# Optimization experiments

Hardware: AMD Instinct MI355X
Metric: run time of the kernel (lower is better)

The kernel has to match this reference:

```python
import jax, jax.numpy as jnp
from jax import lax


D_MODEL = 1024
BATCH = 16
SEQ = 4096
DEPTH = 2
DEC_BATCH = 2
DEC_SEQ = 16384

GRID_W = 64
HEAD_DIM = 64
NA_HEADS = 8
RW_HEADS = 8
NA_WIDTH = NA_HEADS * HEAD_DIM
RW_WIDTH = RW_HEADS * HEAD_DIM
MIX_WIDTH = NA_WIDTH + RW_WIDTH
WIN_ROWS_MAX = 8
WIN_COLS = 16
DECAY_LORA = 64
AAA_LORA = 64
GATE_LORA = 128
N_DIR = 2
RW_COLS = 3 * RW_WIDTH + N_DIR * DECAY_LORA + N_DIR * AAA_LORA + GATE_LORA
PROJ_WIDTH = 3 * NA_WIDTH + RW_COLS
D_FF = 2816
PLE_DIM = 256
NORM_EPS = 1e-6
LNX_EPS = 64e-5
DECAY_SCALE = 0.606531


def rms_norm(x, g):
    xf = x.astype(jnp.float32)
    y = xf * lax.rsqrt(jnp.mean(xf * xf, axis=-1, keepdims=True) + NORM_EPS)
    return (y * g.astype(jnp.float32)).astype(x.dtype)


def swiglu(x, wg, wu, wd):
    return (jax.nn.silu(x @ wg) * (x @ wu)) @ wd


def centred_shift_delta(u):
    prev = jnp.pad(u[:, :-1], ((0, 0), (1, 0), (0, 0)))
    nxt = jnp.pad(u[:, 1:], ((0, 0), (0, 1), (0, 0)))
    return 0.5 * (prev + nxt) - u


def neighbourhood_attention(q, k, v, rpb):
    B, T, _ = q.shape
    rows = T // GRID_W
    wr = min(WIN_ROWS_MAX, rows)
    scale = HEAD_DIM ** -0.5

    def grid(z):
        return z.reshape(B, rows, GRID_W, NA_HEADS, HEAD_DIM)

    qg = grid(q * scale)
    kg = grid(k)
    vg = grid(v)
    col = jnp.arange(GRID_W)
    col_start = jnp.clip(col - WIN_COLS // 2, 0, GRID_W - WIN_COLS)
    col_idx = col_start[:, None] + jnp.arange(WIN_COLS)[None, :]
    col_bias_idx = col_idx - col[:, None] + (WIN_COLS - 1)

    def one_row(args):
        i, q_row = args
        row_start = jnp.clip(i - wr // 2, 0, rows - wr)
        k_rows = lax.dynamic_slice_in_dim(kg, row_start, wr, axis=1)
        v_rows = lax.dynamic_slice_in_dim(vg, row_start, wr, axis=1)
        k_win = k_rows[:, :, col_idx]
        v_win = v_rows[:, :, col_idx]
        row_bias_idx = row_start + jnp.arange(wr) - i + (WIN_ROWS_MAX - 1)
        bias = rpb[:, row_bias_idx[:, None, None], col_bias_idx[None, :, :]]
        s = jnp.einsum('bjhd,bajchd->bhjac', q_row, k_win).astype(jnp.float32)
        s = s + jnp.transpose(bias, (0, 2, 1, 3)).astype(jnp.float32)[None]
        p = jax.nn.softmax(s.reshape(B, NA_HEADS, GRID_W, wr * WIN_COLS), axis=-1)
        p = p.reshape(B, NA_HEADS, GRID_W, wr, WIN_COLS).astype(v.dtype)
        return jnp.einsum('bhjac,bajchd->bjhd', p, v_win)

    o = lax.map(one_row, (jnp.arange(rows), jnp.moveaxis(qg, 1, 0)))
    return jnp.moveaxis(o, 0, 1).reshape(B, T, NA_WIDTH)


def wkv7_scan(r, w, k, v, a, b, reverse):
    T, B, H, N = r.shape

    def step(S, inp):
        r_t, w_t, k_t, v_t, a_t, b_t = inp
        sa = jnp.einsum('bhvk,bhk->bhv', S, a_t)
        S = S * w_t[:, :, None, :] + sa[..., None] * b_t[:, :, None, :] + v_t[..., None] * k_t[:, :, None, :]
        y = jnp.einsum('bhvk,bhk->bhv', S, r_t)
        return S, y

    S0 = jnp.zeros((B, H, N, N), jnp.float32)
    _, y = lax.scan(step, S0, (r, w, k, v, a, b), reverse=reverse)
    return y


def rwkv7_bidirectional(u, mu, w0, w_up, a0, a_up, g_up, k_k, k_a, r_k, lnx_w, lnx_b):
    B, T, _ = u.shape
    out_dtype = u.dtype
    u = (u + mu * centred_shift_delta(u)).astype(jnp.float32)
    r = u[..., 0:RW_WIDTH]
    k = u[..., RW_WIDTH:2 * RW_WIDTH]
    v = u[..., 2 * RW_WIDTH:3 * RW_WIDTH]
    lo = 3 * RW_WIDTH
    w_low = [u[..., lo + d * DECAY_LORA:lo + (d + 1) * DECAY_LORA] for d in range(N_DIR)]
    lo = lo + N_DIR * DECAY_LORA
    a_low = [u[..., lo + d * AAA_LORA:lo + (d + 1) * AAA_LORA] for d in range(N_DIR)]
    lo = lo + N_DIR * AAA_LORA
    g_low = u[..., lo:lo + GATE_LORA]

    def heads(z):
        return z.reshape(B, T, RW_HEADS, HEAD_DIM)

    def tmajor(z):
        return jnp.swapaxes(z, 0, 1)

    g = jax.nn.sigmoid(g_low) @ g_up.astype(jnp.float32)
    kk = heads(k * k_k)
    kk = kk / jnp.maximum(jnp.sqrt(jnp.sum(kk * kk, axis=-1, keepdims=True)), 1e-12)
    rh = heads(r)
    vh = heads(v)
    wkv = None
    bonus = None
    for d in range(N_DIR):
        z = w0[d] + jnp.tanh(w_low[d]) @ w_up[d]
        w = jnp.exp(-DECAY_SCALE * jax.nn.sigmoid(z.astype(jnp.float32)))
        a = jax.nn.sigmoid((a0[d] + a_low[d] @ a_up[d]).astype(jnp.float32))
        kd = heads(k * (1.0 + (a - 1.0) * k_a))
        ah = heads(a)
        y = wkv7_scan(tmajor(rh), tmajor(heads(w)), tmajor(kd), tmajor(vh), tmajor(-kk), tmajor(kk * ah), reverse=(d == 1))
        y = tmajor(y)
        bd = jnp.sum(rh * kd * r_k, axis=-1, keepdims=True) * vh
        wkv = y if wkv is None else wkv + y
        bonus = bd if bonus is None else bonus + bd
    mean = jnp.mean(wkv, axis=-1, keepdims=True)
    var = jnp.mean(jnp.square(wkv - mean), axis=-1, keepdims=True)
    yn = ((wkv - mean) * lax.rsqrt(var + LNX_EPS)).reshape(B, T, RW_WIDTH) * lnx_w + lnx_b
    out = (yn + bonus.reshape(B, T, RW_WIDTH)) * g
    return out.astype(out_dtype)


def encoder_trunk(x, p, w):
    h = x
    for i in range(DEPTH):
        h = h + 0.5 * swiglu(rms_norm(h, w['ffn1_norm'][i]), w['ffn1_wg'][i], w['ffn1_wu'][i], w['ffn1_wd'][i])
        n = rms_norm(h, w['mix_norm'][i])
        proj = n @ w['w_in'][i]
        q = proj[..., 0:NA_WIDTH]
        k = proj[..., NA_WIDTH:2 * NA_WIDTH]
        v = proj[..., 2 * NA_WIDTH:3 * NA_WIDTH]
        y_na = neighbourhood_attention(q, k, v, w['na_rpb'][i])
        y_rw = rwkv7_bidirectional(proj[..., 3 * NA_WIDTH:], w['rw_mu'][i], w['rw_w0'][i], w['rw_w_up'][i],
                                   w['rw_a0'][i], w['rw_a_up'][i], w['rw_g_up'][i], w['rw_k_k'][i],
                                   w['rw_k_a'][i], w['rw_r_k'][i], w['rw_lnx_w'][i], w['rw_lnx_b'][i])
        h = h + jnp.concatenate([y_na, y_rw], axis=-1) @ w['w_out'][i]
        h = h + 0.5 * swiglu(rms_norm(h, w['ffn2_norm'][i]), w['ffn2_wg'][i], w['ffn2_wu'][i], w['ffn2_wd'][i])
        gate = jax.nn.sigmoid(rms_norm(h, w['ple_norm'][i]) @ w['ple_gate'][i])
        h = h + gate * (p[i] @ w['ple_up'][i])
    return rms_norm(h, w['final_norm'])


def setup_inputs(seed: int = 0) -> dict:
    key = jax.random.key(seed)
    ks = jax.random.split(key, 40)
    f32 = jnp.float32

    def nrm(k, shape, scale):
        return jax.random.normal(k, shape, f32) * scale

    L = DEPTH
    return {
        'x_prompt': nrm(ks[0], (BATCH, SEQ, D_MODEL), 1.0),
        'x_sample': nrm(ks[1], (DEC_BATCH, DEC_SEQ, D_MODEL), 1.0),
        'p_prompt': nrm(ks[2], (DEPTH, BATCH, SEQ, PLE_DIM), 1.0),
        'p_sample': nrm(ks[3], (DEPTH, DEC_BATCH, DEC_SEQ, PLE_DIM), 1.0),
        'ffn1_norm': 1.0 + nrm(ks[4], (L, D_MODEL), 0.05),
        'ffn1_wg': nrm(ks[5], (L, D_MODEL, D_FF), D_MODEL ** -0.5),
        'ffn1_wu': nrm(ks[6], (L, D_MODEL, D_FF), D_MODEL ** -0.5),
        'ffn1_wd': nrm(ks[7], (L, D_FF, D_MODEL), D_FF ** -0.5),
        'mix_norm': 1.0 + nrm(ks[8], (L, D_MODEL), 0.05),
        'w_in': nrm(ks[9], (L, D_MODEL, PROJ_WIDTH), D_MODEL ** -0.5),
        'na_rpb': nrm(ks[10], (L, NA_HEADS, 2 * WIN_ROWS_MAX - 1, 2 * WIN_COLS - 1), 0.5),
        'rw_mu': jax.random.uniform(ks[11], (L, RW_COLS), f32),
        'rw_w0': -1.0 + nrm(ks[12], (L, N_DIR, RW_WIDTH), 1.5),
        'rw_w_up': nrm(ks[13], (L, N_DIR, DECAY_LORA, RW_WIDTH), 0.5 * DECAY_LORA ** -0.5),
        'rw_a0': nrm(ks[14], (L, N_DIR, RW_WIDTH), 0.5),
        'rw_a_up': nrm(ks[15], (L, N_DIR, AAA_LORA, RW_WIDTH), 0.5 * AAA_LORA ** -0.5),
        'rw_g_up': nrm(ks[16], (L, GATE_LORA, RW_WIDTH), GATE_LORA ** -0.5),
        'rw_k_k': 0.85 + nrm(ks[17], (L, RW_WIDTH), 0.05),
        'rw_k_a': 1.0 + nrm(ks[18], (L, RW_WIDTH), 0.05),
        'rw_r_k': nrm(ks[19], (L, RW_HEADS, HEAD_DIM), 0.1),
        'rw_lnx_w': 1.0 + nrm(ks[20], (L, RW_WIDTH), 0.05),
        'rw_lnx_b': nrm(ks[21], (L, RW_WIDTH), 0.01),
        'w_out': nrm(ks[22], (L, MIX_WIDTH, D_MODEL), MIX_WIDTH ** -0.5),
        'ffn2_norm': 1.0 + nrm(ks[23], (L, D_MODEL), 0.05),
        'ffn2_wg': nrm(ks[24], (L, D_MODEL, D_FF), D_MODEL ** -0.5),
        'ffn2_wu': nrm(ks[25], (L, D_MODEL, D_FF), D_MODEL ** -0.5),
        'ffn2_wd': nrm(ks[26], (L, D_FF, D_MODEL), D_FF ** -0.5),
        'ple_norm': 1.0 + nrm(ks[27], (L, D_MODEL), 0.05),
        'ple_gate': nrm(ks[28], (L, D_MODEL, D_MODEL), D_MODEL ** -0.5),
        'ple_up': nrm(ks[29], (L, PLE_DIM, D_MODEL), PLE_DIM ** -0.5),
        'final_norm': 1.0 + nrm(ks[30], (D_MODEL,), 0.05),
    }


def reference(x_prompt, x_sample, p_prompt, p_sample, ffn1_norm, ffn1_wg, ffn1_wu, ffn1_wd, mix_norm, w_in,
              na_rpb, rw_mu, rw_w0, rw_w_up, rw_a0, rw_a_up, rw_g_up, rw_k_k, rw_k_a, rw_r_k, rw_lnx_w,
              rw_lnx_b, w_out, ffn2_norm, ffn2_wg, ffn2_wu, ffn2_wd, ple_norm, ple_gate, ple_up, final_norm):
    weights = dict(ffn1_norm=ffn1_norm, ffn1_wg=ffn1_wg, ffn1_wu=ffn1_wu, ffn1_wd=ffn1_wd, mix_norm=mix_norm,
                   w_in=w_in, na_rpb=na_rpb, rw_mu=rw_mu, rw_w0=rw_w0, rw_w_up=rw_w_up, rw_a0=rw_a0,
                   rw_a_up=rw_a_up, rw_g_up=rw_g_up, rw_k_k=rw_k_k, rw_k_a=rw_k_a, rw_r_k=rw_r_k,
                   rw_lnx_w=rw_lnx_w, rw_lnx_b=rw_lnx_b, w_out=w_out, ffn2_norm=ffn2_norm, ffn2_wg=ffn2_wg,
                   ffn2_wu=ffn2_wu, ffn2_wd=ffn2_wd, ple_norm=ple_norm, ple_gate=ple_gate, ple_up=ple_up,
                   final_norm=final_norm)
    y_prompt = encoder_trunk(x_prompt, p_prompt, weights)
    y_sample = encoder_trunk(x_sample, p_sample, weights)
    return (y_prompt, y_sample)
```

## Files before the change

### kernel.hip

```cpp
#include <hip/hip_runtime.h>
#include <hip/hip_cooperative_groups.h>
#include <cstdio>
#include <cstdint>
namespace cg = cooperative_groups;
#ifndef PHM
#define PHM 0xFFFF
#endif
#define PH(k) ((PHM >> (k)) & 1)

#define LAS __attribute__((address_space(3)))
typedef _Float16 h16;
typedef _Float16 h16x2 __attribute__((ext_vector_type(2)));
typedef _Float16 h16x4 __attribute__((ext_vector_type(4)));
typedef _Float16 h16x8 __attribute__((ext_vector_type(8)));
typedef _Float16 h16x8a __attribute__((ext_vector_type(8), may_alias));
typedef float f32x2 __attribute__((ext_vector_type(2)));
typedef float f32x4 __attribute__((ext_vector_type(4)));
typedef unsigned u32x2 __attribute__((ext_vector_type(2)));
typedef unsigned u32x4 __attribute__((ext_vector_type(4)));
typedef unsigned u32x4a __attribute__((ext_vector_type(4), may_alias));

constexpr int D = 1024, FF = 2816, MP = 65536, MS = 32768, M = MP + MS, TP = 4096, TS = 16384, PLE = 256;
constexpr int NPROJ = 3584;
constexpr int NTHREADS = 512, NWAVES = 8;
// ... 217 lines not shown
        const float* res = (u.pm * BM < MP) ? res_p : res_s;
#pragma unroll
        for (int ai = 0; ai < 2; ++ai)
#pragma unroll
            for (int m = 0; m < 4; ++m) {
                const int row = row0 + ai * HALF + m * 16; const size_t off = (size_t)row * D + col0; float sq = 0.f;
#pragma unroll
                for (int bj = 0; bj < 2; ++bj)
#pragma unroll
                    for (int n = 0; n < 2; ++n) { const size_t o = off + bj * HALF + n * 16; const f32x4 r = *(const f32x4*)(res + o); const f32x4 v = r + acc[ai][bj][m][n] * alpha;
                        *(f32x4*)(out + o) = v; u32x2 w; w.x = pk2h(v.x, v.y); w.y = pk2h(v.z, v.w); *(u32x2*)(o16 + o) = w; sq += (v.x * v.x + v.y * v.y) + (v.z * v.z + v.w * v.w); }
                sq += __shfl_xor(sq, 16); sq += __shfl_xor(sq, 32);
                if (fq == 0) ss[(size_t)row * 16 + u.pn * 4 + wc] = sq;
                asm volatile("" ::: "memory");
            }
    }
};
struct EpiProj {
    static constexpr bool PERM = true;
    h16* mix; h16* kna; size_t bufstep; h16* lows; const float* ss;
    __device__ __forceinline__ void operator()(const Acc& acc, const Unit& u, int wr, int wc, int fr, int fq) const {
        const int pn = u.pn; h16* base; int ldc, c0; float sc = 1.f; int nbj = 2;
        if (pn < 2) { base = mix; ldc = 1024; c0 = pn * 256; sc = 0.125f; }
        else if (pn < 12) { base = kna + (size_t)((pn - 2) >> 1) * bufstep; ldc = 512; c0 = ((pn - 2) & 1) * 256; }
        else { base = lows; ldc = 384; c0 = (pn - 12) * 256; if (pn == 13) nbj = 1; }
        const int row0 = u.pm * BM + wr * 64 + fr, col0 = c0 + wc * 32 + 8 * fq;
#pragma unroll
        for (int ai = 0; ai < 2; ++ai)
#pragma unroll
            for (int m = 0; m < 4; ++m) {
                const int row = row0 + ai * HALF + m * 16; const float rs = row_rstd(ss, row) * sc;
#pragma unroll
                for (int bj = 0; bj < 2; ++bj) if (bj < nbj) {
                    const f32x4 v0 = acc[ai][bj][m][0] * rs, v1 = acc[ai][bj][m][1] * rs;
                    u32x4 w; w.x = pk2h(v0.x, v0.y); w.y = pk2h(v0.z, v0.w); w.z = pk2h(v1.x, v1.y); w.w = pk2h(v1.z, v1.w);
                    *(u32x4*)(base + (size_t)row * ldc + col0 + bj * HALF) = w; }
            }
    }
};
struct EpiPU {
    static constexpr bool PERM = true;
    h16* O;
    __device__ __forceinline__ void operator()(const Acc& acc, const Unit& u, int wr, int wc, int fr, int fq) const {
        const int row0 = u.pm * BM + wr * 64 + fr, col0 = u.pn * BM + wc * 32 + 8 * fq;
#pragma unroll
        for (int ai = 0; ai < 2; ++ai)
#pragma unroll
            for (int m = 0; m < 4; ++m) {
                const int row = row0 + ai * HALF + m * 16;
#pragma unroll
                for (int bj = 0; bj < 2; ++bj) {
                    const f32x4 v0 = acc[ai][bj][m][0], v1 = acc[ai][bj][m][1];
                    u32x4 w; w.x = pk2h(v0.x, v0.y); w.y = pk2h(v0.z, v0.w); w.z = pk2h(v1.x, v1.y); w.w = pk2h(v1.z, v1.w);
                    *(u32x4*)(O + (size_t)row * D + col0 + bj * HALF) = w; }
            }
    }
};
struct EpiPle {
    static constexpr bool PERM = false;
    float* out; h16* o16; float* ssw; const float* ssr; const h16* pu;
    __device__ __forceinline__ void operator()(const Acc& acc, const Unit& u, int wr, int wc, int fr, int fq) const {
        const int row0 = u.pm * BM + wr * 64 + fr, col0 = u.pn * BM + wc * 32 + 4 * fq;
#pragma unroll
        for (int ai = 0; ai < 2; ++ai)
#pragma unroll
            for (int m = 0; m < 4; ++m) {
                const int row = row0 + ai * HALF + m * 16; const size_t off = (size_t)row * D + col0; float sq = 0.f; const float rs = row_rstd(ssr, row);
#pragma unroll
                for (int bj = 0; bj < 2; ++bj)
#pragma unroll
                    for (int n = 0; n < 2; ++n) { const size_t o = off + bj * HALF + n * 16; const f32x4 r = *(const f32x4*)(out + o); const h16x4 p = *(const h16x4*)(pu + o);
                        const f32x4 a = acc[ai][bj][m][n] * rs; f32x4 v;
                        v.x = r.x + sigmoidf_(a.x) * (float)p.x; v.y = r.y + sigmoidf_(a.y) * (float)p.y; v.z = r.z + sigmoidf_(a.z) * (float)p.z; v.w = r.w + sigmoidf_(a.w) * (float)p.w;
                        *(f32x4*)(out + o) = v; u32x2 w; w.x = pk2h(v.x, v.y); w.y = pk2h(v.z, v.w); *(u32x2*)(o16 + o) = w; sq += (v.x * v.x + v.y * v.y) + (v.z * v.z + v.w * v.w); }
                sq += __shfl_xor(sq, 16); sq += __shfl_xor(sq, 32);
                if (fq == 0) ssw[(size_t)row * 16 + u.pn * 4 + wc] = sq;
                asm volatile("" ::: "memory");
            }
    }
};
}

__device__ __forceinline__ void convert_matrix(const float* W, int K, int N, const float* gamma, h16* WT, int mode, LAS float* scr, int gw, int NGW, int lane) {
    const int nblk = N / 32, nitems = (K / 64) * nblk;
    for (int item = gw; item < nitems; item += NGW) {
        const int kb = item / nblk, nb = item % nblk, k0 = 64 * kb, n0 = 32 * nb;
        const int drow0 = (mode == 0) ? n0 : ((n0 >> 7) * 256 + (n0 & 127) + (mode == 2 ? 128 : 0));
#pragma unroll 8
        for (int i = 0; i < 32; ++i) { const int kk = 2 * i + (lane >> 5); float v = W[(size_t)(k0 + kk) * N + n0 + (lane & 31)]; if (gamma) v *= gamma[k0 + kk]; scr[kk * 33 + (lane & 31)] = v; }
        asm volatile("s_waitcnt lgkmcnt(0)" ::: "memory");
        const int c = lane & 7;
#pragma unroll
        for (int j = 0; j < 4; ++j) { const int n = (lane >> 3) + 8 * j; const LAS float* s = scr + (8 * c) * 33 + n;
            u32x4 o; o.x = pk2h(s[0 * 33], s[1 * 33]); o.y = pk2h(s[2 * 33], s[3 * 33]); o.z = pk2h(s[4 * 33], s[5 * 33]); o.w = pk2h(s[6 * 33], s[7 * 33]);
            *(u32x4*)(WT + (size_t)(drow0 + n) * K + k0 + 8 * c) = o; }
        asm volatile("s_waitcnt lgkmcnt(0)" ::: "memory");
    }
}

__device__ __forceinline__ void phase_convert(const Args& a, int layer, LAS unsigned char* lds, int tid, int lane, int wave, int bid, int G) {
    LAS float* scr = (LAS float*)(lds + wave * 16384);
    const int gw = bid * NWAVES + wave, NGW = G * NWAVES;
    h16* W = (h16*)(a.ws + WS_W);
    const size_t l = (size_t)layer;
    convert_matrix(a.in[I_F1G] + l * D * FF, D, FF, a.in[I_F1N] + l * D, W + W_FFN1U, 1, scr, gw, NGW, lane);
    convert_matrix(a.in[I_F1U] + l * D * FF, D, FF, a.in[I_F1N] + l * D, W + W_FFN1U, 2, scr, gw, NGW, lane);
    convert_matrix(a.in[I_F1D] + l * FF * D, FF, D, nullptr, W + W_FFN1D, 0, scr, gw, NGW, lane);
    convert_matrix(a.in[I_WIN] + l * D * 3456, D, 3456, a.in[I_MIXN] + l * D, W + W_IN, 0, scr, gw, NGW, lane);
    convert_matrix(a.in[I_WOUT] + l * D * D, D, D, nullptr, W + W_OUT, 0, scr, gw, NGW, lane);
    convert_matrix(a.in[I_F2G] + l * D * FF, D, FF, a.in[I_F2N] + l * D, W + W_FFN2U, 1, scr, gw, NGW, lane);
    convert_matrix(a.in[I_F2U] + l * D * FF, D, FF, a.in[I_F2N] + l * D, W + W_FFN2U, 2, scr, gw, NGW, lane);
    convert_matrix(a.in[I_F2D] + l * FF * D, FF, D, nullptr, W + W_FFN2D, 0, scr, gw, NGW, lane);
    convert_matrix(a.in[I_PLEG] + l * D * D, D, D, a.in[I_PLEN] + l * D, W + W_GATE, 0, scr, gw, NGW, lane);
    convert_matrix(a.in[I_PLEU] + l * PLE * D, PLE, D, nullptr, W + W_UP, 0, scr, gw, NGW, lane);
    { u32x4* z = (u32x4*)(W + W_IN + (size_t)3456 * 1024); const int n16 = 128 * 1024 * 2 / 16;
      for (int i = bid * NTHREADS + tid; i < n16; i += G * NTHREADS) z[i] = (u32x4){0u, 0u, 0u, 0u}; }
    if (layer == 0) {
        unsigned char* ws = a.ws; h16* Hp = GB_H16B(0); h16* Hs = GB_H16B(1); float* ss = (float*)(a.ws + WS_SSB);
        for (int m = gw; m < M; m += NGW) {
            h16* H = (m < MP) ? Hp : Hs;
            const float* xr = (m < MP) ? a.in[I_XP] + (size_t)m * D : a.in[I_XS] + (size_t)(m - MP) * D;
            const f32x4* x4 = (const f32x4*)xr + lane; float s = 0.f;
            u32x2* o = (u32x2*)(H + (size_t)m * D) + lane;
#pragma unroll
            for (int j = 0; j < 4; ++j) { const f32x4 v = x4[64 * j]; s += (v.x * v.x + v.y * v.y) + (v.z * v.z + v.w * v.w); u32x2 w; w.x = pk2h(v.x, v.y); w.y = pk2h(v.z, v.w); o[64 * j] = w; }
            s = wave_sum(s);
            if (lane < 16) ss[(size_t)m * 16 + lane] = (lane == 0) ? s : 0.f;
        }
    }
}

__device__ __forceinline__ void convert_p(const Args& a, int layer, int g, int nb, int cb, int tid) {
    unsigned char* ws = a.ws; const int rows = g ? MS : MP, row0 = g ? MP : 0;
    u32x2* o = (u32x2*)(GB_P16(g) + (size_t)row0 * PLE);
    const f32x4* p = (const f32x4*)((g ? a.in[I_PS] + (size_t)layer * MS * PLE : a.in[I_PP] + (size_t)layer * MP * PLE));
    const int N4 = rows * PLE / 4;
    for (int i = cb * NTHREADS + tid; i < N4; i += nb * NTHREADS) { const f32x4 v = p[i]; u32x2 w; w.x = pk2h(v.x, v.y); w.y = pk2h(v.z, v.w); o[i] = w; }
}

constexpr int NA_PITCH = 144;
constexpr int NA_VOFF = 512 * NA_PITCH;
constexpr int NA_PP = 67;
__device__ __forceinline__ void na_item(const Args& a, int layer, int item, LAS unsigned char* lds, int tid, int lane, int wave) {
    int tok0, i, rows;
    if (item < 1024) { tok0 = (item >> 6) * TP; i = item & 63; rows = 64; } else { const int it2 = item - 1024; tok0 = MP + (it2 >> 8) * TS; i = it2 & 255; rows = 256; }
    int rs = i - 4; rs = rs < 0 ? 0 : (rs > rows - 8 ? rows - 8 : rs);
    unsigned char* ws = a.ws; const int g = item < 1024 ? 0 : 1;
    h16* MIX = GB_MIX(g); const h16* KNA = GB_KNA(g); const h16* VNA = GB_VNA(g);
    const float* rpb = a.in[I_RPB] + (size_t)layer * 8 * 15 * 31;
    const int wtok0 = tok0 + rs * 64;
    const int j = lane, aw = wave;
    const int tokq = tok0 + i * 64 + j;
    int cs = j - 8; cs = cs < 0 ? 0 : (cs > 48 ? 48 : cs);
#pragma unroll 1
    for (int h = 0; h < 8; ++h) {
#pragma unroll
        for (int it = 0; it < 8; ++it) { const int key = (tid >> 3) + 64 * it, ch = tid & 7;
            const u32x4 kv = *(const u32x4*)(KNA + (size_t)(wtok0 + key) * 512 + h * 64 + ch * 8);
            const u32x4 vv = *(const u32x4*)(VNA + (size_t)(wtok0 + key) * 512 + h * 64 + ch * 8);
            *(LAS u32x4*)(lds + key * NA_PITCH + ch * 16) = kv; *(LAS u32x4*)(lds + NA_VOFF + key * NA_PITCH + ch * 16) = vv; }
        u32x4 qv[8];
#pragma unroll
        for (int c = 0; c < 8; ++c) qv[c] = *(const u32x4*)(MIX + (size_t)tokq * 1024 + h * 64 + c * 8);
        __syncthreads();
        float sc[16];
        const float* bias = rpb + ((size_t)h * 15 + (rs + aw - i + 7)) * 31 + (cs - j + 15);
#pragma unroll
        for (int c = 0; c < 16; ++c) {
            const LAS unsigned char* kp = lds + (aw * 64 + cs + c) * NA_PITCH; float s = 0.f;
#pragma unroll
            for (int c8 = 0; c8 < 8; ++c8) { const u32x4 kk = *(const LAS u32x4*)(kp + c8 * 16); s = dot8(qv[c8], kk, s); }
            sc[c] = s + bias[c];
            asm volatile("" ::: "memory");
        }
        float mx = sc[0];
#pragma unroll
        for (int c = 1; c < 16; ++c) mx = fmaxf(mx, sc[c]);
        float l = 0.f;
#pragma unroll
        for (int c = 0; c < 16; ++c) { sc[c] = __expf(sc[c] - mx); l += sc[c]; }
        float o[64];
#pragma unroll
        for (int d = 0; d < 64; ++d) o[d] = 0.f;
#pragma unroll
        for (int c = 0; c < 16; ++c) {
            const LAS unsigned char* vp = lds + NA_VOFF + (aw * 64 + cs + c) * NA_PITCH; const float p = sc[c];
#pragma unroll
            for (int c8 = 0; c8 < 8; ++c8) { const u32x4 vv = *(const LAS u32x4*)(vp + c8 * 16);
#pragma unroll
                for (int e = 0; e < 4; ++e) { const unsigned ve = vv[e]; o[c8 * 8 + 2 * e] = fma_mix_lo(p, ve, o[c8 * 8 + 2 * e]); o[c8 * 8 + 2 * e + 1] = fma_mix_hi(p, ve, o[c8 * 8 + 2 * e + 1]); } }
            asm volatile("" ::: "memory");
        }
        __syncthreads();
        LAS float* part = (LAS float*)lds + (size_t)(aw * 64 + j) * NA_PP;
#pragma unroll
        for (int d = 0; d < 64; ++d) part[d] = o[d];
        part[64] = mx; part[65] = l;
        __syncthreads();
        {
            const int jq = tid & 63, e8 = tid >> 6;
            float mw[8], M_ = -3.0e38f;
#pragma unroll
            for (int w = 0; w < 8; ++w) { mw[w] = ((const LAS float*)lds)[(size_t)(w * 64 + jq) * NA_PP + 64]; M_ = fmaxf(M_, mw[w]); }
            float L = 0.f, ov[8];
#pragma unroll
            for (int e = 0; e < 8; ++e) ov[e] = 0.f;
#pragma unroll
            for (int w = 0; w < 8; ++w) { const float f = __expf(mw[w] - M_); const LAS float* pw = (const LAS float*)lds + (size_t)(w * 64 + jq) * NA_PP; L += f * pw[65];
#pragma unroll
                for (int e = 0; e < 8; ++e) ov[e] += f * pw[e8 * 8 + e]; }
            const float inv = 1.0f / L;
            u32x4 w4; w4.x = pk2h(ov[0] * inv, ov[1] * inv); w4.y = pk2h(ov[2] * inv, ov[3] * inv); w4.z = pk2h(ov[4] * inv, ov[5] * inv); w4.w = pk2h(ov[6] * inv, ov[7] * inv);
            *(u32x4*)(MIX + (size_t)(tok0 + i * 64 + jq) * 1024 + h * 64 + e8 * 8) = w4;
        }
        __syncthreads();
    }
}

__device__ __forceinline__ float shiftmix(const h16* base, size_t stride, int t, int T, float mu) {
    const float c = (float)base[0];
    const float p = (t > 0) ? (float)*(base - stride) : 0.f;
    const float n = (t < T - 1) ? (float)*(base + stride) : 0.f;
    return c + mu * (0.5f * (p + n) - c);
}
constexpr int SC_CH = 32;
constexpr int SC_OPB = SC_CH * 6 * 64 * 4;
constexpr int SC_YOFF = 2 * SC_OPB;
constexpr int SC_YB = SC_CH * 64 * 4;
constexpr int SC_XOFF = SC_YOFF + 2 * SC_YB;
constexpr int SC_ZOFF = SC_XOFF + 8192;
static_assert(SC_ZOFF + 4 * 4096 <= LDS_BYTES, "scan LDS");
__device__ __forceinline__ float wave_sum_fast(float v) {
    v = row16_sum(v);
    { const auto r = __builtin_amdgcn_permlane16_swap(__builtin_bit_cast(unsigned, v), __builtin_bit_cast(unsigned, v), false, false);
      const unsigned r0 = r[0], r1 = r[1]; v = __builtin_bit_cast(float, r0) + __builtin_bit_cast(float, r1); }
    { const auto r = __builtin_amdgcn_permlane32_swap(__builtin_bit_cast(unsigned, v), __builtin_bit_cast(unsigned, v), false, false);
      const unsigned r0 = r[0], r1 = r[1]; v = __builtin_bit_cast(float, r0) + __builtin_bit_cast(float, r1); }
    return v;
}
__device__ __forceinline__ float mix3(h16 p, h16 c, h16 n, float mu) { const float cf = (float)c; return cf + mu * (0.5f * ((float)p + (float)n) - cf); }
struct ScanWin { h16 r[10], k[10], v[10], wl[10], al[10]; };
template <int R>
__device__ __forceinline__ void scan_flush(LAS unsigned char* lds, int cf, int pw, int lane, int d, int T, int tok0, int h, int rowbase, h16* Yf, h16* Yb) {
    const LAS float* yb = (const LAS float*)(lds + SC_YOFF + (cf & 1) * SC_YB);
    const int s = pw * 8 + (lane >> 3); const int g = cf * SC_CH + s; const int t = d ? (T - 1 - g) : g;
    if (R == 4) {
        const int r8 = (lane & 7) * 8;
        const f32x4 y0 = *(const LAS f32x4*)(yb + s * 64 + r8), y1 = *(const LAS f32x4*)(yb + s * 64 + r8 + 4);
        u32x4 w4; w4.x = pk2h(y0.x, y0.y); w4.y = pk2h(y0.z, y0.w); w4.z = pk2h(y1.x, y1.y); w4.w = pk2h(y1.z, y1.w);
        if (d == 0) *(u32x4*)(Yf + (size_t)(tok0 + t) * 1024 + 512 + h * 64 + r8) = w4; else *(u32x4*)(Yb + (size_t)(tok0 + t) * 512 + h * 64 + r8) = w4;
    } else {
        const int r4 = (lane & 7) * 4;
        const f32x4 y0 = *(const LAS f32x4*)(yb + s * 32 + r4);
        u32x2 w2; w2.x = pk2h(y0.x, y0.y); w2.y = pk2h(y0.z, y0.w);
        if (d == 0) *(u32x2*)(Yf + (size_t)(tok0 + t) * 1024 + 512 + h * 64 + rowbase + r4) = w2; else *(u32x2*)(Yb + (size_t)(tok0 + t) * 512 + h * 64 + rowbase + r4) = w2;
    }
}
template <int R>
__device__ __forceinline__ void scan_item(const Args& a, int layer, int q, int rowhalf, LAS unsigned char* lds, int tid, int lane, int wave) {
    int tok0, T, h, d;
    if (q < 32) { tok0 = MP + (q >> 4) * TS; T = TS; h = (q >> 1) & 7; d = q & 1; } else { const int q2 = q - 32; tok0 = (q2 >> 4) * TP; T = TP; h = (q2 >> 1) & 7; d = q2 & 1; }
    const int nch = T / SC_CH, rowbase = rowhalf * 16 * R;
    unsigned char* ws = a.ws; const int g = q < 32 ? 1 : 0;
    const h16* RR = GB_RR(g); const h16* RK = GB_RK(g); const h16* RV = GB_RV(g); const h16* LOWS = GB_LOWS(g);
    h16* Yf = GB_MIX(g); h16* Yb = GB_YB(g); float* BSC = GB_BSC(g);
    const size_t l = (size_t)layer;
    if (wave >= 4) {
        const int pw = wave - 4, j = lane, col = h * 64 + j;
        const float* mu = a.in[I_MU] + l * 1920;
        const float mu_r = mu[col], mu_k = mu[512 + col], mu_v = mu[1024 + col], mu_wl = mu[1536 + d * 64 + j], mu_al = mu[1536 + 128 + d * 64 + j];
        const float k_k = a.in[I_KK][l * 512 + col], k_a = a.in[I_KA][l * 512 + col], r_k = a.in[I_RK][l * 512 + col];
        const float w0 = a.in[I_W0][(l * 2 + d) * 512 + col], a0 = a.in[I_A0][(l * 2 + d) * 512 + col];
        h16x8 bw[4][2], ba[4][2];
        { const int n = lane & 15, kg = lane >> 4;
          const float* wu = a.in[I_WUP] + ((l * 2 + d) * 64 + 8 * kg) * 512 + h * 64 + n; const float* au = a.in[I_AUP] + ((l * 2 + d) * 64 + 8 * kg) * 512 + h * 64 + n;
#pragma unroll
          for (int ks = 0; ks < 2; ++ks) {
#pragma unroll
              for (int e = 0; e < 8; ++e) {
                  const float w_0 = wu[0], w_1 = wu[16], w_2 = wu[32], w_3 = wu[48], a_0 = au[0], a_1 = au[16], a_2 = au[32], a_3 = au[48];
                  wu += 512; au += 512; asm volatile("" : "+v"(wu), "+v"(au));
                  bw[0][ks][e] = (h16)w_0; bw[1][ks][e] = (h16)w_1; bw[2][ks][e] = (h16)w_2; bw[3][ks][e] = (h16)w_3;
                  ba[0][ks][e] = (h16)a_0; ba[1][ks][e] = (h16)a_1; ba[2][ks][e] = (h16)a_2; ba[3][ks][e] = (h16)a_3; }
              wu += 24 * 512; au += 24 * 512; asm volatile("" : "+v"(wu), "+v"(au)); } }
        LAS float* zl = (LAS float*)(lds + SC_ZOFF + pw * 4096);
        LAS unsigned char* xsb = lds + SC_XOFF + pw * 2048;
        ScanWin cur, nxt;
#define SCAN_LOAD_WIN(W_, cp_) do { const int g0_ = (cp_) * SC_CH + pw * 8; \
            _Pragma("unroll") for (int w = 0; w < 10; ++w) { const int tt = d ? (T - 1 - g0_) + 1 - w : g0_ - 1 + w; const bool ok = (tt >= 0) && (tt < T); const size_t tok = (size_t)(tok0 + (ok ? tt : 0)); \
                const h16 z_ = (h16)0.f; const h16 r_ = RR[tok * 512 + col], k_ = RK[tok * 512 + col], v_ = RV[tok * 512 + col], wl_ = LOWS[tok * 384 + d * 64 + j], al_ = LOWS[tok * 384 + 128 + d * 64 + j]; \
                W_.r[w] = ok ? r_ : z_; W_.k[w] = ok ? k_ : z_; W_.v[w] = ok ? v_ : z_; W_.wl[w] = ok ? wl_ : z_; W_.al[w] = ok ? al_ : z_; } } while (0)
        SCAN_LOAD_WIN(cur, 0);
        for (int c = -1; c < nch; ++c) {
            if (c >= 1) scan_flush<R>(lds, c - 1, pw, lane, d, T, tok0, h, rowbase, Yf, Yb);
            if (c + 1 < nch) {
                const int cp = c + 1; LAS float* op = (LAS float*)(lds + (cp & 1) * SC_OPB);
                if (c + 2 < nch) SCAN_LOAD_WIN(nxt, c + 2);
#pragma unroll
                for (int s8 = 0; s8 < 8; ++s8) {
                    const float wl = mix3(cur.wl[s8], cur.wl[s8 + 1], cur.wl[s8 + 2], mu_wl);
                    const float al = mix3(cur.al[s8], cur.al[s8 + 1], cur.al[s8 + 2], mu_al);
                    const float e2 = __expf(2.0f * wl); const float th = 1.0f - 2.0f * __builtin_amdgcn_rcpf(e2 + 1.0f);
                    LAS h16* xs = (LAS h16*)(xsb + s8 * 256);
                    xs[j] = (h16)th; xs[64 + j] = (h16)al;
                }
                {
                    const LAS unsigned char* xr = xsb + (lane & 7) * 256 + (lane >> 4) * 16;
                    const h16x8 xw0 = *(const LAS h16x8a*)(xr), xw1 = *(const LAS h16x8a*)(xr + 64), xa0 = *(const LAS h16x8a*)(xr + 128), xa1 = *(const LAS h16x8a*)(xr + 192);
                    f32x4 accw[4], acca[4];
#pragma unroll
                    for (int nt = 0; nt < 4; ++nt) {
                        accw[nt] = __builtin_amdgcn_mfma_f32_16x16x32_f16(xw0, bw[nt][0], (f32x4){0.f, 0.f, 0.f, 0.f}, 0, 0, 0);
                        accw[nt] = __builtin_amdgcn_mfma_f32_16x16x32_f16(xw1, bw[nt][1], accw[nt], 0, 0, 0);
                        acca[nt] = __builtin_amdgcn_mfma_f32_16x16x32_f16(xa0, ba[nt][0], (f32x4){0.f, 0.f, 0.f, 0.f}, 0, 0, 0);
                        acca[nt] = __builtin_amdgcn_mfma_f32_16x16x32_f16(xa1, ba[nt][1], acca[nt], 0, 0, 0); }
                    if (lane < 32) {
                        LAS float* zw = zl + (4 * (lane >> 4)) * 64 + (lane & 15);
#pragma unroll
                        for (int nt = 0; nt < 4; ++nt)
#pragma unroll
                            for (int r = 0; r < 4; ++r) { zw[r * 64 + 16 * nt] = accw[nt][r]; zw[512 + r * 64 + 16 * nt] = acca[nt][r]; }
                    }
                }
#pragma unroll
                for (int s8 = 0; s8 < 8; ++s8) {
                    const int s = pw * 8 + s8; const int g = cp * SC_CH + s; const int t = d ? (T - 1 - g) : g; const size_t tok = (size_t)(tok0 + t);
                    const float rr = mix3(cur.r[s8], cur.r[s8 + 1], cur.r[s8 + 2], mu_r);
                    const float kk0 = mix3(cur.k[s8], cur.k[s8 + 1], cur.k[s8 + 2], mu_k);
                    const float vv = mix3(cur.v[s8], cur.v[s8 + 1], cur.v[s8 + 2], mu_v);
                    const float z = w0 + zl[s8 * 64 + j], az = a0 + zl[512 + s8 * 64 + j];
                    const float wdec = __expf(-0.606531f * sigmoidf_(z)); const float av = sigmoidf_(az);
                    float kk = kk0 * k_k; const float n2 = wave_sum_fast(kk * kk); kk = kk * __builtin_amdgcn_rcpf(fmaxf(__builtin_amdgcn_sqrtf(n2), 1e-12f));
                    const float kd = kk0 * (1.0f + (av - 1.0f) * k_a); const float bb = kk * av;
                    const float bs = wave_sum_fast(rr * kd * r_k);
                    if (lane == 0 && rowhalf == 0) BSC[(tok * 8 + h) * 2 + d] = bs;
                    LAS float* o = op + s * 384 + j;
                    o[0] = -kk; o[64] = wdec; o[128] = bb; o[192] = kd; o[256] = rr; o[320] = vv;
                }
                cur = nxt;
            }
            __syncthreads();
        }
        scan_flush<R>(lds, nch - 1, pw, lane, d, T, tok0, h, rowbase, Yf, Yb);
#undef SCAN_LOAD_WIN
    } else {
        constexpr int RL = R / 2;
        const int ri = lane >> 3, ci = lane & 7;
        const int yrow = wave * 8 * RL + ri * RL, vrow = rowbase + yrow;
        f32x2 S[RL][4];
#pragma unroll
        for (int i = 0; i < RL; ++i)
#pragma unroll
            for (int c2 = 0; c2 < 4; ++c2) S[i][c2] = (f32x2){0.f, 0.f};
        typedef float vecR __attribute__((ext_vector_type(RL)));
        __syncthreads();
        for (int c = 0; c < nch; ++c) {
            const LAS f32x4* op = (const LAS f32x4*)(lds + (c & 1) * SC_OPB);
            LAS float* yb = (LAS float*)(lds + SC_YOFF + (c & 1) * SC_YB);
            f32x4 a0 = op[2 * ci], a1 = op[2 * ci + 1], w0 = op[16 + 2 * ci], w1 = op[17 + 2 * ci], b0 = op[32 + 2 * ci], b1 = op[33 + 2 * ci];
            f32x4 k0 = op[48 + 2 * ci], k1 = op[49 + 2 * ci], r0 = op[64 + 2 * ci], r1 = op[65 + 2 * ci]; vecR v4 = *(const LAS vecR*)((const LAS float*)op + 320 + vrow);
#pragma unroll 2
            for (int s = 0; s < SC_CH; ++s) {
                const int sn = (s + 1 < SC_CH) ? s + 1 : s; const LAS f32x4* on = op + sn * 96;
                const f32x4 na0 = on[2 * ci], na1 = on[2 * ci + 1], nw0 = on[16 + 2 * ci], nw1 = on[17 + 2 * ci], nb0 = on[32 + 2 * ci], nb1 = on[33 + 2 * ci];
                const f32x4 nk0 = on[48 + 2 * ci], nk1 = on[49 + 2 * ci], nr0 = on[64 + 2 * ci], nr1 = on[65 + 2 * ci]; const vecR nv4 = *(const LAS vecR*)((const LAS float*)on + 320 + vrow);
                const f32x2 av[4] = {{a0.x, a0.y}, {a0.z, a0.w}, {a1.x, a1.y}, {a1.z, a1.w}}, wv[4] = {{w0.x, w0.y}, {w0.z, w0.w}, {w1.x, w1.y}, {w1.z, w1.w}};
                const f32x2 bv[4] = {{b0.x, b0.y}, {b0.z, b0.w}, {b1.x, b1.y}, {b1.z, b1.w}}, kv[4] = {{k0.x, k0.y}, {k0.z, k0.w}, {k1.x, k1.y}, {k1.z, k1.w}};
                const f32x2 rv[4] = {{r0.x, r0.y}, {r0.z, r0.w}, {r1.x, r1.y}, {r1.z, r1.w}};
                float sa[RL];
#pragma unroll
                for (int i = 0; i < RL; ++i) { f32x2 p = S[i][0] * av[0]; p = S[i][1] * av[1] + p; p = S[i][2] * av[2] + p; p = S[i][3] * av[3] + p;
                    float t = p.x + p.y; t += dpp_f<0xB1>(t); t += dpp_f<0x4E>(t); t += dpp_f<0x141>(t); sa[i] = t; }
                vecR y;
#pragma unroll
                for (int i = 0; i < RL; ++i) { const f32x2 sa2 = {sa[i], sa[i]}, v2 = {v4[i], v4[i]};
#pragma unroll
                    for (int c2 = 0; c2 < 4; ++c2) S[i][c2] = S[i][c2] * wv[c2] + sa2 * bv[c2] + v2 * kv[c2];
                    f32x2 p = S[i][0] * rv[0]; p = S[i][1] * rv[1] + p; p = S[i][2] * rv[2] + p; p = S[i][3] * rv[3] + p;
                    float t = p.x + p.y; t += dpp_f<0xB1>(t); t += dpp_f<0x4E>(t); t += dpp_f<0x141>(t); y[i] = t; }
                if (ci == 0) *(LAS vecR*)(yb + s * (32 * RL) + yrow) = y;
                a0 = na0; a1 = na1; w0 = nw0; w1 = nw1; b0 = nb0; b1 = nb1; k0 = nk0; k1 = nk1; r0 = nr0; r1 = nr1; v4 = nv4;
            }
            __syncthreads();
        }
    }
}

__device__ __forceinline__ void rwpost_tile(const Args& a, int layer, int tile, LAS unsigned char* lds, int tid, int lane, int wave, const h16x2 (&gup)[64]) {
    const size_t l = (size_t)layer; const int col = tid, h = wave;
    const int m0 = tile * 64; int tok0s, T; if (m0 < MP) { T = TP; tok0s = (m0 / TP) * TP; } else { T = TS; tok0s = MP + ((m0 - MP) / TS) * TS; }
    unsigned char* ws = a.ws; const int g = m0 < MP ? 0 : 1;
    const h16* LOWS = GB_LOWS(g); const h16* RV = GB_RV(g); h16* MIX = GB_MIX(g); const h16* Yb = GB_YB(g); const float* BSC = GB_BSC(g);
    const float* mu = a.in[I_MU] + l * 1920;
    LAS h16* G = (LAS h16*)lds;
    { const int c = tid & 127; const float mug = mu[1536 + 256 + c];
#pragma unroll 4
      for (int e = tid; e < 64 * 128; e += NTHREADS) { const int tk = e >> 7; const int m = m0 + tk; const int t = m - tok0s;
        const float gl = shiftmix(LOWS + (size_t)m * 384 + 256 + c, 384, t, T, mug); G[e] = (h16)sigmoidf_(gl); } }
    const float mu_v = mu[1024 + col], lw = a.in[I_LNW][l * 512 + col], lb = a.in[I_LNB][l * 512 + col];
    __syncthreads();
#pragma unroll 1
    for (int tk0 = 0; tk0 < 64; tk0 += 8) {
        h16 ym[8], yb[8], rv[10]; float b0[8], b1[8];
#pragma unroll
        for (int w = 0; w < 10; ++w) { const int m = m0 + tk0 - 1 + w; const int t = m - tok0s; const bool ok = (t >= 0) && (t < T); const h16 v = RV[(size_t)(ok ? m : m0) * 512 + col]; rv[w] = ok ? v : (h16)0.f; }
#pragma unroll
        for (int jj = 0; jj < 8; ++jj) { const size_t m = (size_t)(m0 + tk0 + jj); ym[jj] = MIX[m * 1024 + 512 + col]; yb[jj] = Yb[m * 512 + col]; b0[jj] = BSC[(m * 8 + h) * 2]; b1[jj] = BSC[(m * 8 + h) * 2 + 1]; }
#pragma unroll
        for (int jj = 0; jj < 8; ++jj) {
            const int tk = tk0 + jj; const size_t m = (size_t)(m0 + tk);
            float gg = 0.f;
#pragma unroll
            for (int c8 = 0; c8 < 16; ++c8) { const u32x4 x = *(const LAS u32x4a*)((const LAS unsigned char*)G + tk * 256 + c8 * 16);
                gg = dot8w(x, gup[c8 * 4 + 0], gup[c8 * 4 + 1], gup[c8 * 4 + 2], gup[c8 * 4 + 3], gg); }
            const float wkv = (float)ym[jj] + (float)yb[jj];
            const float mean = wave_sum_fast(wkv) * (1.0f / 64.0f); const float dv = wkv - mean; const float var = wave_sum_fast(dv * dv) * (1.0f / 64.0f);
            const float yn = dv * __builtin_amdgcn_rsqf(var + 64e-5f) * lw + lb;
            const float vv = mix3(rv[jj], rv[jj + 1], rv[jj + 2], mu_v);
            MIX[m * 1024 + 512 + col] = (h16)((yn + (b0[jj] + b1[jj]) * vv) * gg);
        }
    }
    __syncthreads();
}

#define STAGE_ARGS const Args& args, int layer, int g, int nb, int cb, LAS unsigned char* lds
#define FRESH_TID int tid = threadIdx.x; asm volatile("" : "+v"(tid)); const int lane = tid & 63, wave = __builtin_amdgcn_readfirstlane(tid >> 6); (void)lane; (void)wave;
__device__ __forceinline__ int g_rows(int g) { return g ? MS : MP; }
__device__ __forceinline__ int g_pm0(int g) { return g ? MP / 256 : 0; }
template <class Epi> __device__ __forceinline__ void run_gemm(LAS unsigned char* lds, const h16* A, int lda, const h16* Bt, int N, int K, int g, int nb, int cb, const Epi& E, int tid) {
    pg8::Gemm gm{A, Bt, g_rows(g), N, K, lda}; pg8::StaticOrder S; S.init(g_rows(g), N, nb, cb, g_pm0(g)); pg8::gemm_phase(lds, gm, S, E, tid);
}
__device__ __forceinline__ void st_ffn_up(STAGE_ARGS, int which) {
    FRESH_TID unsigned char* ws = args.ws; const h16* W = (const h16*)(ws + WS_W);
    pg8::EpiSwiglu E{GB_ACT(g), (const float*)(ws + (which ? WS_SSA : WS_SSB))};
    run_gemm(lds, which ? GB_H16(g) : GB_H16B(g), D, W + (which ? W_FFN2U : W_FFN1U), 2 * FF, D, g, nb, cb, E, tid);
}
__device__ __forceinline__ void st_ffn_down(STAGE_ARGS, int which) {
    FRESH_TID unsigned char* ws = args.ws; const h16* W = (const h16*)(ws + WS_W); float* out = args.out;
    const bool first = (which == 0 && layer == 0);
    const float* rp = first ? args.in[I_XP] : (const float*)out; const float* rsm = first ? args.in[I_XS] - (size_t)MP * D : (const float*)out;
    pg8::EpiResid E{rp, rsm, out, GB_H16(g), (float*)(ws + WS_SSA), 0.5f};
    run_gemm(lds, GB_ACT(g), FF, W + (which ? W_FFN2D : W_FFN1D), D, FF, g, nb, cb, E, tid);
}
__device__ __forceinline__ void st_win(STAGE_ARGS) {
    FRESH_TID unsigned char* ws = args.ws; const h16* W = (const h16*)(ws + WS_W);
    pg8::EpiProj E{GB_MIX(g), GB_KNA(g), (size_t)512 * g_rows(g), GB_LOWS(g), (const float*)(ws + WS_SSA)};
    run_gemm(lds, GB_H16(g), D, W + W_IN, NPROJ, D, g, nb, cb, E, tid);
}
__device__ __forceinline__ void st_wout(STAGE_ARGS) {
    FRESH_TID unsigned char* ws = args.ws; const h16* W = (const h16*)(ws + WS_W); float* out = args.out;
    pg8::EpiResid E{out, out, out, GB_H16(g), (float*)(ws + WS_SSA), 1.0f};
    run_gemm(lds, GB_MIX(g), D, W + W_OUT, D, D, g, nb, cb, E, tid);
}
__device__ __forceinline__ void st_pu(STAGE_ARGS) {
    FRESH_TID unsigned char* ws = args.ws; const h16* W = (const h16*)(ws + WS_W);
    int kpu = PLE; asm volatile("" : "+s"(kpu));
    pg8::EpiPU E{GB_PU(g)};
    run_gemm(lds, GB_P16(g), kpu, W + W_UP, D, kpu, g, nb, cb, E, tid);
}
__device__ __forceinline__ void st_ple(STAGE_ARGS) {
    FRESH_TID unsigned char* ws = args.ws; const h16* W = (const h16*)(ws + WS_W); float* out = args.out;
    pg8::EpiPle E{out, GB_H16B(g), (float*)(ws + WS_SSB), (const float*)(ws + WS_SSA), GB_PU(g)};
    run_gemm(lds, GB_H16(g), D, W + W_GATE, D, D, g, nb, cb, E, tid);
}
__device__ __forceinline__ void st_rwpost(STAGE_ARGS) {
    FRESH_TID const int t0 = g ? MP / 64 : 0, nt = g_rows(g) / 64;
    h16x2 gup[64];
    { const float* gu = args.in[I_GUP] + (size_t)layer * 128 * 512 + tid;
#pragma unroll
      for (int i2 = 0; i2 < 64; ++i2) { const float g0 = gu[0], g1 = gu[512]; gu += 1024; asm volatile("" : "+v"(gu)); gup[i2] = (h16x2){(h16)g0, (h16)g1}; } }
    for (int tile = cb; tile < nt; tile += nb) rwpost_tile(args, layer, t0 + tile, lds, tid, lane, wave, gup);
}
__device__ __forceinline__ void st_convp(STAGE_ARGS) { FRESH_TID convert_p(args, layer, g, nb, cb, tid); }

__device__ __forceinline__ void sub_sync(unsigned* ctr, unsigned target) {
    asm volatile("s_waitcnt vmcnt(0) lgkmcnt(0)" ::: "memory");
    __syncthreads();
    if (threadIdx.x == 0) {
        __builtin_amdgcn_fence(__ATOMIC_RELEASE, "agent"); asm volatile("s_waitcnt vmcnt(0)" ::: "memory");
        __hip_atomic_fetch_add(ctr, 1u, __ATOMIC_RELAXED, __HIP_MEMORY_SCOPE_AGENT);
        while (__hip_atomic_load(ctr, __ATOMIC_RELAXED, __HIP_MEMORY_SCOPE_AGENT) < target) __builtin_amdgcn_s_sleep(2);
    }
    __syncthreads();
    __builtin_amdgcn_fence(__ATOMIC_ACQUIRE, "agent"); asm volatile("s_waitcnt vmcnt(0)" ::: "memory");
}

constexpr int NSB = 32;
__global__ void __launch_bounds__(NTHREADS, 2) fwd_megakernel(Args args) {
    extern __shared__ __attribute__((aligned(16))) unsigned char lds_raw[];
    LAS unsigned char* lds = (LAS unsigned char*)lds_raw;
    cg::grid_group grid = cg::this_grid();
    const int bid = blockIdx.x, G = gridDim.x;
    const int NPB = G - NSB, pb = bid - NSB;
    unsigned* ctr = (unsigned*)(args.ws + WS_CTR);
    if (bid == 0 && threadIdx.x == 0) __hip_atomic_store(ctr, 0u, __ATOMIC_RELAXED, __HIP_MEMORY_SCOPE_AGENT);
    unsigned sbt = 0;
#define SUBSYNC() do { sbt += (unsigned)NPB; sub_sync(ctr, sbt); } while (0)

    for (int layer = 0; layer < 2; ++layer) {
        { FRESH_TID phase_convert(args, layer, lds, tid, lane, wave, bid, G); }
        grid_sync(grid);
        st_ffn_up(args, layer, 1, G, bid, lds, 0); grid_sync(grid);
        st_ffn_down(args, layer, 1, G, bid, lds, 0); grid_sync(grid);
        st_win(args, layer, 1, G, bid, lds); grid_sync(grid);
        { FRESH_TID for (int it = 1024 + bid; it < 1536; it += G) na_item(args, layer, it, lds, tid, lane, wave); }
        grid_sync(grid);
        if (bid < NSB) {
            FRESH_TID scan_item<4>(args, layer, bid, 0, lds, tid, lane, wave);
        } else {
            st_ffn_up(args, layer, 0, NPB, pb, lds, 0); SUBSYNC();
            st_ffn_down(args, layer, 0, NPB, pb, lds, 0); SUBSYNC();
            st_win(args, layer, 0, NPB, pb, lds); SUBSYNC();
            { FRESH_TID
              scan_item<4>(args, layer, 32 + pb, 0, lds, tid, lane, wave); __syncthreads();
              if (pb < 2 * (256 - NPB)) { scan_item<2>(args, layer, 32 + NPB + (pb >> 1), pb & 1, lds, tid, lane, wave); __syncthreads(); }
              else { for (int it = pb - 2 * (256 - NPB); it < 1024; it += NPB - 2 * (256 - NPB)) na_item(args, layer, it, lds, tid, lane, wave); } }
            SUBSYNC();
            st_rwpost(args, layer, 0, NPB, pb, lds); SUBSYNC();
            st_wout(args, layer, 0, NPB, pb, lds); SUBSYNC();
            st_ffn_up(args, layer, 0, NPB, pb, lds, 1);
        }
        grid_sync(grid);
        st_rwpost(args, layer, 1, G, bid, lds); st_ffn_down(args, layer, 0, G, bid, lds, 1); st_convp(args, layer, 0, G, bid, lds); grid_sync(grid);
        st_wout(args, layer, 1, G, bid, lds); st_pu(args, layer, 0, G, bid, lds); grid_sync(grid);
        st_ffn_up(args, layer, 1, G, bid, lds, 1); st_ple(args, layer, 0, G, bid, lds); grid_sync(grid);
        st_ffn_down(args, layer, 1, G, bid, lds, 1); st_convp(args, layer, 1, G, bid, lds); grid_sync(grid);
        st_pu(args, layer, 1, G, bid, lds); grid_sync(grid);
        st_ple(args, layer, 1, G, bid, lds); grid_sync(grid);
    }
    {
        FRESH_TID
        const float* SSB = (const float*)(args.ws + WS_SSB); float* out = args.out;
        const int gw = bid * NWAVES + wave, NGW = G * NWAVES; const f32x4* gm = (const f32x4*)args.in[I_FINAL] + lane;
        f32x4 gv[4];
#pragma unroll
        for (int j = 0; j < 4; ++j) gv[j] = gm[64 * j];
        for (int m = gw; m < M; m += NGW) {
            const float rs = row_rstd(SSB, m); f32x4* o = (f32x4*)(out + (size_t)m * D) + lane;
#pragma unroll
            for (int j = 0; j < 4; ++j) { const f32x4 v = o[64 * j]; o[64 * j] = v * rs * gv[j]; }
        }
    }
}

extern "C" void kernel_launch(void* const* d_in, const int* in_sizes, int n_in, void* d_out, int out_size, void* d_ws, size_t ws_size, hipStream_t stream) {
    static int grid = 0;
    if (grid == 0) {
        if (n_in != N_IN || out_size != M * D || ws_size < WS_END) { fprintf(stderr, "kernel_launch: unexpected shapes (n_in %d, out %d, ws %zu)\n", n_in, out_size, ws_size); grid = -1; return; }
        int dev = 0, cus = 0, per_cu = 0;
        (void)hipGetDevice(&dev); (void)hipDeviceGetAttribute(&cus, hipDeviceAttributeMultiprocessorCount, dev);
        (void)hipFuncSetAttribute((const void*)fwd_megakernel, hipFuncAttributeMaxDynamicSharedMemorySize, LDS_BYTES);
        (void)hipOccupancyMaxActiveBlocksPerMultiprocessor(&per_cu, (const void*)fwd_megakernel, NTHREADS, LDS_BYTES);
        if (per_cu < 1) fprintf(stderr, "kernel_launch: occupancy query says %d blocks per CU\n", per_cu);
        grid = cus;
        if (grid != 256) fprintf(stderr, "kernel_launch: grid %d (expected 256)\n", grid);
        if (grid <= NSB + 64) { fprintf(stderr, "kernel_launch: grid too small\n"); grid = -1; return; }
    }
    if (grid < 0) return;
    Args a{};
    for (int i = 0; i < N_IN; ++i) a.in[i] = (const float*)d_in[i];
    a.out = (float*)d_out; a.ws = (unsigned char*)d_ws;
    void* kargs[] = {&a};
    hipError_t e = hipLaunchCooperativeKernel((const void*)fwd_megakernel, dim3(grid), dim3(NTHREADS), kargs, LDS_BYTES, stream);
    if (e != hipSuccess) fprintf(stderr, "kernel_launch: cooperative launch failed: %s\n", hipGetErrorString(e));
}
```

Before: 17.93 ms.

## Prefetch NA K/V per head into registers, hoist bias, widen scan unroll, batch final norm

The neighbourhood-attention loop now loads the next head's K/V tiles into registers while the current head computes, and seeds the scores with the relative-position bias before the barrier. The scan keeps its shift-window values in fp32, normalises with a single rsq instead of sqrt plus rcp, and unrolls the inner recurrence by 4 with no clamp on the next-step index. The final RMS-norm pass handles two rows per iteration to get more loads in flight. These changes aim to hide global-memory latency and cut ALU work, but they raise register pressure in both the NA and scan paths. The unclamped next-step read in the scan also touches one row past the last step.

```diff
diff --git a/kernel.hip b/kernel.hip
--- a/kernel.hip
+++ b/kernel.hip
@@ -393,26 +393,33 @@
     const int j = lane, aw = wave;
     const int tokq = tok0 + i * 64 + j;
     int cs = j - 8; cs = cs < 0 ? 0 : (cs > 48 ? 48 : cs);
+    u32x4 kreg[8], vreg[8];
+    const size_t kvoff = (size_t)(wtok0 + (tid >> 3)) * 512 + (tid & 7) * 8;
+#pragma unroll
+    for (int it = 0; it < 8; ++it) { kreg[it] = *(const u32x4*)(KNA + kvoff + (size_t)it * (64 * 512)); vreg[it] = *(const u32x4*)(VNA + kvoff + (size_t)it * (64 * 512)); }
 #pragma unroll 1
     for (int h = 0; h < 8; ++h) {
 #pragma unroll
         for (int it = 0; it < 8; ++it) { const int key = (tid >> 3) + 64 * it, ch = tid & 7;
-            const u32x4 kv = *(const u32x4*)(KNA + (size_t)(wtok0 + key) * 512 + h * 64 + ch * 8);
-            const u32x4 vv = *(const u32x4*)(VNA + (size_t)(wtok0 + key) * 512 + h * 64 + ch * 8);
-            *(LAS u32x4*)(lds + key * NA_PITCH + ch * 16) = kv; *(LAS u32x4*)(lds + NA_VOFF + key * NA_PITCH + ch * 16) = vv; }
+            *(LAS u32x4*)(lds + key * NA_PITCH + ch * 16) = kreg[it]; *(LAS u32x4*)(lds + NA_VOFF + key * NA_PITCH + ch * 16) = vreg[it]; }
         u32x4 qv[8];
 #pragma unroll
         for (int c = 0; c < 8; ++c) qv[c] = *(const u32x4*)(MIX + (size_t)tokq * 1024 + h * 64 + c * 8);
+        float sc[16];
+        { const float* bias = rpb + ((size_t)h * 15 + (rs + aw - i + 7)) * 31 + (cs - j + 15);
+#pragma unroll
+          for (int c = 0; c < 16; ++c) sc[c] = bias[c]; }
         __syncthreads();
-        float sc[16];
-        const float* bias = rpb + ((size_t)h * 15 + (rs + aw - i + 7)) * 31 + (cs - j + 15);
+        if (h + 1 < 8) {
+#pragma unroll
+            for (int it = 0; it < 8; ++it) { kreg[it] = *(const u32x4*)(KNA + kvoff + (size_t)it * (64 * 512) + (h + 1) * 64); vreg[it] = *(const u32x4*)(VNA + kvoff + (size_t)it * (64 * 512) + (h + 1) * 64); }
+        }
 #pragma unroll
         for (int c = 0; c < 16; ++c) {
-            const LAS unsigned char* kp = lds + (aw * 64 + cs + c) * NA_PITCH; float s = 0.f;
+            const LAS unsigned char* kp = lds + (aw * 64 + cs + c) * NA_PITCH; float s = sc[c];
 #pragma unroll
             for (int c8 = 0; c8 < 8; ++c8) { const u32x4 kk = *(const LAS u32x4*)(kp + c8 * 16); s = dot8(qv[c8], kk, s); }
-            sc[c] = s + bias[c];
-            asm volatile("" ::: "memory");
+            sc[c] = s;
         }
         float mx = sc[0];
 #pragma unroll
@@ -480,7 +487,8 @@
     return v;
 }
 __device__ __forceinline__ float mix3(h16 p, h16 c, h16 n, float mu) { const float cf = (float)c; return cf + mu * (0.5f * ((float)p + (float)n) - cf); }
-struct ScanWin { h16 r[10], k[10], v[10], wl[10], al[10]; };
+struct ScanWin { float r[10], k[10], v[10], wl[10], al[10]; };
+__device__ __forceinline__ float mix3f(float p, float c, float n, float mu) { return c + mu * (0.5f * (p + n) - c); }
 template <int R>
 __device__ __forceinline__ void scan_flush(LAS unsigned char* lds, int cf, int pw, int lane, int d, int T, int tok0, int h, int rowbase, h16* Yf, h16* Yb) {
     const LAS float* yb = (const LAS float*)(lds + SC_YOFF + (cf & 1) * SC_YB);
@@ -530,7 +538,7 @@
 #define SCAN_LOAD_WIN(W_, cp_) do { const int g0_ = (cp_) * SC_CH + pw * 8; \
             _Pragma("unroll") for (int w = 0; w < 10; ++w) { const int tt = d ? (T - 1 - g0_) + 1 - w : g0_ - 1 + w; const bool ok = (tt >= 0) && (tt < T); const size_t tok = (size_t)(tok0 + (ok ? tt : 0)); \
                 const h16 z_ = (h16)0.f; const h16 r_ = RR[tok * 512 + col], k_ = RK[tok * 512 + col], v_ = RV[tok * 512 + col], wl_ = LOWS[tok * 384 + d * 64 + j], al_ = LOWS[tok * 384 + 128 + d * 64 + j]; \
-                W_.r[w] = ok ? r_ : z_; W_.k[w] = ok ? k_ : z_; W_.v[w] = ok ? v_ : z_; W_.wl[w] = ok ? wl_ : z_; W_.al[w] = ok ? al_ : z_; } } while (0)
+                W_.r[w] = (float)(ok ? r_ : z_); W_.k[w] = (float)(ok ? k_ : z_); W_.v[w] = (float)(ok ? v_ : z_); W_.wl[w] = (float)(ok ? wl_ : z_); W_.al[w] = (float)(ok ? al_ : z_); } } while (0)
         SCAN_LOAD_WIN(cur, 0);
         for (int c = -1; c < nch; ++c) {
             if (c >= 1) scan_flush<R>(lds, c - 1, pw, lane, d, T, tok0, h, rowbase, Yf, Yb);
@@ -539,8 +547,8 @@
                 if (c + 2 < nch) SCAN_LOAD_WIN(nxt, c + 2);
 #pragma unroll
                 for (int s8 = 0; s8 < 8; ++s8) {
-                    const float wl = mix3(cur.wl[s8], cur.wl[s8 + 1], cur.wl[s8 + 2], mu_wl);
-                    const float al = mix3(cur.al[s8], cur.al[s8 + 1], cur.al[s8 + 2], mu_al);
+                    const float wl = mix3f(cur.wl[s8], cur.wl[s8 + 1], cur.wl[s8 + 2], mu_wl);
+                    const float al = mix3f(cur.al[s8], cur.al[s8 + 1], cur.al[s8 + 2], mu_al);
                     const float e2 = __expf(2.0f * wl); const float th = 1.0f - 2.0f * __builtin_amdgcn_rcpf(e2 + 1.0f);
                     LAS h16* xs = (LAS h16*)(xsb + s8 * 256);
                     xs[j] = (h16)th; xs[64 + j] = (h16)al;
@@ -566,12 +574,12 @@
 #pragma unroll
                 for (int s8 = 0; s8 < 8; ++s8) {
                     const int s = pw * 8 + s8; const int g = cp * SC_CH + s; const int t = d ? (T - 1 - g) : g; const size_t tok = (size_t)(tok0 + t);
-                    const float rr = mix3(cur.r[s8], cur.r[s8 + 1], cur.r[s8 + 2], mu_r);
-                    const float kk0 = mix3(cur.k[s8], cur.k[s8 + 1], cur.k[s8 + 2], mu_k);
-                    const float vv = mix3(cur.v[s8], cur.v[s8 + 1], cur.v[s8 + 2], mu_v);
+                    const float rr = mix3f(cur.r[s8], cur.r[s8 + 1], cur.r[s8 + 2], mu_r);
+                    const float kk0 = mix3f(cur.k[s8], cur.k[s8 + 1], cur.k[s8 + 2], mu_k);
+                    const float vv = mix3f(cur.v[s8], cur.v[s8 + 1], cur.v[s8 + 2], mu_v);
                     const float z = w0 + zl[s8 * 64 + j], az = a0 + zl[512 + s8 * 64 + j];
                     const float wdec = __expf(-0.606531f * sigmoidf_(z)); const float av = sigmoidf_(az);
-                    float kk = kk0 * k_k; const float n2 = wave_sum_fast(kk * kk); kk = kk * __builtin_amdgcn_rcpf(fmaxf(__builtin_amdgcn_sqrtf(n2), 1e-12f));
+                    float kk = kk0 * k_k; const float n2 = wave_sum_fast(kk * kk); kk = kk * __builtin_amdgcn_rsqf(fmaxf(n2, 1e-24f));
                     const float kd = kk0 * (1.0f + (av - 1.0f) * k_a); const float bb = kk * av;
                     const float bs = wave_sum_fast(rr * kd * r_k);
                     if (lane == 0 && rowhalf == 0) BSC[(tok * 8 + h) * 2 + d] = bs;
@@ -600,9 +608,9 @@
             LAS float* yb = (LAS float*)(lds + SC_YOFF + (c & 1) * SC_YB);
             f32x4 a0 = op[2 * ci], a1 = op[2 * ci + 1], w0 = op[16 + 2 * ci], w1 = op[17 + 2 * ci], b0 = op[32 + 2 * ci], b1 = op[33 + 2 * ci];
             f32x4 k0 = op[48 + 2 * ci], k1 = op[49 + 2 * ci], r0 = op[64 + 2 * ci], r1 = op[65 + 2 * ci]; vecR v4 = *(const LAS vecR*)((const LAS float*)op + 320 + vrow);
-#pragma unroll 2
+#pragma unroll 4
             for (int s = 0; s < SC_CH; ++s) {
-                const int sn = (s + 1 < SC_CH) ? s + 1 : s; const LAS f32x4* on = op + sn * 96;
+                const LAS f32x4* on = op + (s + 1) * 96;
                 const f32x4 na0 = on[2 * ci], na1 = on[2 * ci + 1], nw0 = on[16 + 2 * ci], nw1 = on[17 + 2 * ci], nb0 = on[32 + 2 * ci], nb1 = on[33 + 2 * ci];
                 const f32x4 nk0 = on[48 + 2 * ci], nk1 = on[49 + 2 * ci], nr0 = on[64 + 2 * ci], nr1 = on[65 + 2 * ci]; const vecR nv4 = *(const LAS vecR*)((const LAS float*)on + 320 + vrow);
                 const f32x2 av[4] = {{a0.x, a0.y}, {a0.z, a0.w}, {a1.x, a1.y}, {a1.z, a1.w}}, wv[4] = {{w0.x, w0.y}, {w0.z, w0.w}, {w1.x, w1.y}, {w1.z, w1.w}};
@@ -776,10 +784,14 @@
         f32x4 gv[4];
 #pragma unroll
         for (int j = 0; j < 4; ++j) gv[j] = gm[64 * j];
-        for (int m = gw; m < M; m += NGW) {
-            const float rs = row_rstd(SSB, m); f32x4* o = (f32x4*)(out + (size_t)m * D) + lane;
-#pragma unroll
-            for (int j = 0; j < 4; ++j) { const f32x4 v = o[64 * j]; o[64 * j] = v * rs * gv[j]; }
+        for (int m = gw; m < M; m += 2 * NGW) {
+            const int m2 = m + NGW;
+            const float rs = row_rstd(SSB, m), rs2 = row_rstd(SSB, m2); f32x4* o = (f32x4*)(out + (size_t)m * D) + lane; f32x4* o2 = (f32x4*)(out + (size_t)m2 * D) + lane;
+            f32x4 v[4], v2[4];
+#pragma unroll
+            for (int j = 0; j < 4; ++j) { v[j] = o[64 * j]; v2[j] = o2[64 * j]; }
+#pragma unroll
+            for (int j = 0; j < 4; ++j) { o[64 * j] = v[j] * rs * gv[j]; o2[64 * j] = v2[j] * rs2 * gv[j]; }
         }
     }
 }
```

After: 17.76 ms. About the same (-0.9%).
